# Kernel optimization log

Hardware: AMD Instinct MI355X
Metric: run time of the kernel (lower is better)

## Reference

```python
"""Two-layer interleaved hybrid decoder trunk with adaLN conditioning.

Layer i uses token mixer (i mod 2): 0 = stick-breaking attention, 1 = Griffin RG-LRU recurrent block.
Each layer runs: half-step SwiGLU FFN -> token mixer -> half-step SwiGLU FFN (macaron). Each sub-layer is
pre-RMSNorm'd and modulated by a per-sequence conditioning vector c through adaLN shift / scale / gate.
The trunk ends with one RMSNorm.

Inputs:  x (BATCH, SEQ, D_MODEL) float32, c (BATCH, D_MODEL) float32, plus learned parameters.
Output:  (BATCH, SEQ, D_MODEL).
"""
import jax, jax.numpy as jnp
from jax import lax

D_MODEL = 1024
BATCH = 8
SEQ = 2048
DEPTH = 2

N_MIXERS = 2
SB_HEADS = 16
SB_HEAD_DIM = D_MODEL // SB_HEADS
Q_BLOCK = 128
D_RNN = (D_MODEL * 5) // 4
LRU_BLOCKS = 10
LRU_BLOCK_W = D_RNN // LRU_BLOCKS
CONV_W = 4
LRU_C = 8.0
D_FF = ((8 * D_MODEL // 3 + 127) // 128) * 128
N_SUB = 3
MACARON_W = 0.5
EPS = 1e-6
N_SB_LAYERS = (DEPTH + 1) // 2
N_LRU_LAYERS = DEPTH // 2


def rmsnorm(x, g):
    xf = x.astype(jnp.float32)
    inv = lax.rsqrt(jnp.mean(xf * xf, axis=-1, keepdims=True) + EPS)
    return (xf * inv).astype(x.dtype) * g


def sublayer_input(x, g, mod_j):
    shift, scale, gate = mod_j[:, 0], mod_j[:, 1], mod_j[:, 2]
    h = rmsnorm(x, g) * (1 + scale[:, None, :]) + shift[:, None, :]
    return h, (1 + gate)[:, None, :]


def swiglu(h, w_gu, w_down):
    g, u = jnp.split(h @ w_gu, 2, axis=-1)
    return (jax.nn.silu(g) * u) @ w_down


def stick_breaking_attention(h, w_qkv, w_o):
    B, S, _ = h.shape
    qkv = (h @ w_qkv).reshape(B, S, 3, SB_HEADS, SB_HEAD_DIM)
    qkv = jnp.transpose(qkv, (2, 0, 3, 1, 4)).astype(jnp.float32)
    q = qkv[0] * (SB_HEAD_DIM ** -0.5)
    k, v = qkv[1], qkv[2]
    outs = []
    for blk in range(S // Q_BLOCK):
        t0 = blk * Q_BLOCK
        L = t0 + Q_BLOCK
        z = jnp.einsum('bhqd,bhkd->bhqk', q[:, :, t0:L], k[:, :, :L])
        t_idx = t0 + jnp.arange(Q_BLOCK)
        s_idx = jnp.arange(L)
        mask = s_idx[None, :] < t_idx[:, None]
        log_keep = jnp.where(mask, jax.nn.log_sigmoid(-z), 0.0)
        later = lax.cumsum(log_keep, axis=3, reverse=True) - log_keep
        w = jnp.where(mask, jnp.exp(jax.nn.log_sigmoid(z) + later), 0.0)
        outs.append(jnp.einsum('bhqk,bhkd->bhqd', w, v[:, :, :L]))
    o = jnp.concatenate(outs, axis=2)
    o = jnp.transpose(o, (0, 2, 1, 3)).reshape(B, S, D_MODEL).astype(h.dtype)
    return o @ w_o


def _lin_rec_combine(left, right):
    a1, b1 = left
    a2, b2 = right
    return a1 * a2, a2 * b1 + b2


def rglru_block(h, w_in, conv_w, conv_b, w_r, b_r, w_i, b_i, lam, w_out):
    B, S, _ = h.shape
    gate, xb = jnp.split(h @ w_in, 2, axis=-1)
    xp = jnp.pad(xb, ((0, 0), (CONV_W - 1, 0), (0, 0)))
    xc = conv_b + xp[:, 0:S] * conv_w[0]
    for tap in range(1, CONV_W):
        xc = xc + xp[:, tap:tap + S] * conv_w[tap]
    xblk = xc.reshape(B, S, LRU_BLOCKS, LRU_BLOCK_W)
    r = jax.nn.sigmoid(jnp.einsum('bsnk,nkj->bsnj', xblk, w_r).reshape(B, S, D_RNN) + b_r)
    i = jax.nn.sigmoid(jnp.einsum('bsnk,nkj->bsnj', xblk, w_i).reshape(B, S, D_RNN) + b_i)
    log_a = -LRU_C * r.astype(jnp.float32) * jax.nn.softplus(-lam.astype(jnp.float32))
    a = jnp.exp(log_a)
    b = jnp.sqrt(-jnp.expm1(2.0 * log_a)) * (i * xc).astype(jnp.float32)
    _, hs = lax.associative_scan(_lin_rec_combine, (a, b), axis=1)
    y = jax.nn.gelu(gate) * hs.astype(h.dtype)
    return y @ w_out


def setup_inputs(seed: int = 0) -> dict:
    key = jax.random.key(seed)
    ks = jax.random.split(key, 24)
    D = D_MODEL
    f32 = jnp.float32
    nrm = lambda k, shape, s: jax.random.normal(k, shape, f32) * s
    x = nrm(ks[0], (BATCH, SEQ, D), 1.0)
    c = nrm(ks[1], (BATCH, D), 1.0)
    mod_w = nrm(ks[2], (DEPTH, D, N_SUB * 3 * D), 0.2 * D ** -0.5)
    mod_b = nrm(ks[3], (DEPTH, N_SUB * 3 * D), 0.05)
    norm_g = 1.0 + nrm(ks[4], (DEPTH, N_SUB, D), 0.02)
    ffn_w_gu = nrm(ks[5], (DEPTH, 2, D, 2 * D_FF), D ** -0.5)
    ffn_w_down = nrm(ks[6], (DEPTH, 2, D_FF, D), D_FF ** -0.5)
    sb_w_qkv = nrm(ks[7], (N_SB_LAYERS, D, 3 * D), D ** -0.5)
    sb_w_o = nrm(ks[8], (N_SB_LAYERS, D, D), D ** -0.5)
    lru_w_in = nrm(ks[9], (N_LRU_LAYERS, D, 2 * D_RNN), D ** -0.5)
    lru_conv_w = nrm(ks[10], (N_LRU_LAYERS, CONV_W, D_RNN), CONV_W ** -0.5)
    lru_conv_b = nrm(ks[11], (N_LRU_LAYERS, D_RNN), 0.02)
    lru_w_r = nrm(ks[12], (N_LRU_LAYERS, LRU_BLOCKS, LRU_BLOCK_W, LRU_BLOCK_W), LRU_BLOCK_W ** -0.5)
    lru_b_r = nrm(ks[13], (N_LRU_LAYERS, D_RNN), 0.1)
    lru_w_i = nrm(ks[14], (N_LRU_LAYERS, LRU_BLOCKS, LRU_BLOCK_W, LRU_BLOCK_W), LRU_BLOCK_W ** -0.5)
    lru_b_i = nrm(ks[15], (N_LRU_LAYERS, D_RNN), 0.1)
    a_c = jax.random.uniform(ks[16], (N_LRU_LAYERS, D_RNN), f32, 0.9, 0.999)
    a0 = a_c ** (1.0 / LRU_C)
    lru_lambda = jnp.log(a0) - jnp.log1p(-a0)
    lru_w_out = nrm(ks[17], (N_LRU_LAYERS, D_RNN, D), D_RNN ** -0.5)
    final_norm_g = 1.0 + nrm(ks[18], (D,), 0.02)
    return {"x": x, "c": c, "mod_w": mod_w, "mod_b": mod_b, "norm_g": norm_g,
            "ffn_w_gu": ffn_w_gu, "ffn_w_down": ffn_w_down,
            "sb_w_qkv": sb_w_qkv, "sb_w_o": sb_w_o,
            "lru_w_in": lru_w_in, "lru_conv_w": lru_conv_w, "lru_conv_b": lru_conv_b,
            "lru_w_r": lru_w_r, "lru_b_r": lru_b_r, "lru_w_i": lru_w_i, "lru_b_i": lru_b_i,
            "lru_lambda": lru_lambda, "lru_w_out": lru_w_out, "final_norm_g": final_norm_g}


def reference(x, c, mod_w, mod_b, norm_g, ffn_w_gu, ffn_w_down, sb_w_qkv, sb_w_o,
              lru_w_in, lru_conv_w, lru_conv_b, lru_w_r, lru_b_r, lru_w_i, lru_b_i,
              lru_lambda, lru_w_out, final_norm_g):
    B = x.shape[0]
    c_act = jax.nn.silu(c)
    for layer in range(DEPTH):
        mod = (c_act @ mod_w[layer] + mod_b[layer]).reshape(B, N_SUB, 3, D_MODEL)
        h, g = sublayer_input(x, norm_g[layer, 0], mod[:, 0])
        x = x + MACARON_W * g * swiglu(h, ffn_w_gu[layer, 0], ffn_w_down[layer, 0])
        h, g = sublayer_input(x, norm_g[layer, 1], mod[:, 1])
        j = layer // N_MIXERS
        if layer % N_MIXERS == 0:
            y = stick_breaking_attention(h, sb_w_qkv[j], sb_w_o[j])
        else:
            y = rglru_block(h, lru_w_in[j], lru_conv_w[j], lru_conv_b[j], lru_w_r[j], lru_b_r[j],
                            lru_w_i[j], lru_b_i[j], lru_lambda[j], lru_w_out[j])
        x = x + g * y
        h, g = sublayer_input(x, norm_g[layer, 2], mod[:, 2])
        x = x + MACARON_W * g * swiglu(h, ffn_w_gu[layer, 1], ffn_w_down[layer, 1])
    return rmsnorm(x, final_norm_g)
```

## Files before the change

kernel.hip:

```cpp
#include <hip/hip_runtime.h>
#include <hip/hip_bf16.h>
#include <cstdio>
#include <cstdint>
#include <cmath>

#ifndef PROBE_DUP
#define PROBE_DUP 0
#endif
#ifndef MK_ONE_LAUNCH
#define MK_ONE_LAUNCH 1
#endif

constexpr int BATCH = 8, SEQ = 2048, D = 1024, M = BATCH * SEQ, FF = 2816, NGU = 2 * FF, NQKV = 3 * D, DR = 1280, NIN = 2 * DR, NMOD = 9 * D, NH = 16, HD = 64;
constexpr float RMS_EPS = 1e-6f;
constexpr float LOG2E = 1.4426950408889634f;

__device__ __forceinline__ int opaque_tid() { int t = threadIdx.x; asm volatile("" : "+v"(t)); return t; }


namespace pg8 {
#define PG8_LAS __attribute__((address_space(3)))
typedef unsigned short bf16_t;
typedef short bf16x8 __attribute__((ext_vector_type(8)));
typedef float f32x4 __attribute__((ext_vector_type(4)));
// ... 279 lines not shown
#pragma unroll
    for (int r = 0; r < 16; ++r) {
        const float e0 = __builtin_amdgcn_exp2f(__builtin_fminf(p0[r], 64.f)), e1 = __builtin_amdgcn_exp2f(__builtin_fminf(p1[r], 64.f));
        float kp0 = __builtin_amdgcn_rcpf(1.0f + e0), kp1 = __builtin_amdgcn_rcpf(1.0f + e1);
        float sg0 = e0 * kp0, sg1 = e1 * kp1;
        if (diag) { const int kk = crow(r, hi); if (kk >= qk) { kp0 = 1.f; sg0 = 0.f; } if (kk + 32 >= qk) { kp1 = 1.f; sg1 = 0.f; } }
        k0v[r] = kp0; k1v[r] = kp1; p0[r] = sg0; p1[r] = sg1;
    }
    float R = carry;
#define SBA_GROUP(P, KV, g) do { \
        const float q2 = KV[4 * (g) + 3], q1 = q2 * KV[4 * (g) + 2], q0 = q1 * KV[4 * (g) + 1], gp = q0 * KV[4 * (g)]; \
        const unsigned own = __float_as_uint(gp); auto rr = __builtin_amdgcn_permlane32_swap(own, own, false, false); \
        const float other = __uint_as_float(rr[0] ^ rr[1] ^ own), pairp = __uint_as_float(rr[0]) * __uint_as_float(rr[1]); \
        const float rin = hi ? R : R * other; \
        P[4 * (g) + 3] *= rin; P[4 * (g) + 2] *= rin * q2; P[4 * (g) + 1] *= rin * q1; P[4 * (g)] *= rin * q0; \
        R *= pairp; } while (0)
    SBA_GROUP(p1, k1v, 3); SBA_GROUP(p1, k1v, 2); SBA_GROUP(p1, k1v, 1); SBA_GROUP(p1, k1v, 0);
    SBA_GROUP(p0, k0v, 3); SBA_GROUP(p0, k0v, 2); SBA_GROUP(p0, k0v, 1); SBA_GROUP(p0, k0v, 0);
#undef SBA_GROUP
    carry = R;
}

__device__ __forceinline__ void attn_unit(int b, int h, int qb, const bf16* Q, const bf16* K, const bf16* V, bf16* O, __attribute__((address_space(3))) char* shm) {
    const int tid = opaque_tid(), lane = tid & 63, r32 = lane & 31, hi = lane >> 5; const int wid = __builtin_amdgcn_readfirstlane(tid >> 6);
    const long rowbase = (long)b * SEQ; const int q0 = qb * QB;
    const bf16* Qw = Q + (rowbase + q0 + wid * QBLK) * DM + h * HD;
    const bf16* Kh = K + rowbase * DM + h * HD, * Vh = V + rowbase * DM + h * HD;
    const unsigned lds0 = (unsigned)(uintptr_t)shm;
    const bf16* ksrc = Kh + (long)lane * DM + wid * 8;
    const bf16* vsrc = Vh + (long)(16 * (wid & 3) + (lane >> 2)) * DM + (wid >> 2) * 32 + (lane & 3) * 8;
    const unsigned kdst = lds0 + LDS_K + wid * 1024, vdst = lds0 + LDS_V + wid * 1024;
#define SBA_DMA_K(t, slot) glds16(ksrc + (long)(t) * KVBLK * DM, (unsigned)__builtin_amdgcn_readfirstlane(kdst + (slot)))
#define SBA_DMA_V(t, slot) glds16(vsrc + (long)(t) * KVBLK * DM, (unsigned)__builtin_amdgcn_readfirstlane(vdst + (slot)))
    const int vb0 = (int)(lds0 + LDS_V) + ((lane >> 4) & 1) * 32 + (lane & 3) * 8 + (4 * hi + ((lane & 15) >> 2)) * 64;
    const lds_cptr shm3 = (lds_cptr)shm;
    const int NT = (q0 + QB) / KVBLK;
    SBA_DMA_K(NT - 1, 0); SBA_DMA_V(NT - 1, 0);
    bf16x8 qr[4];
#pragma unroll
    for (int d0 = 0; d0 < 4; ++d0) qr[d0] = *reinterpret_cast<const bf16x8*>(&Qw[(long)r32 * DM + d0 * 16 + hi * 8]);
    f32x16 o[2]; o[0] = f32x16{}; o[1] = f32x16{};
    float carry = 1.0f;
    const int qw0 = q0 + wid * QBLK;
    int slot = 0;
    for (int t = NT - 1; t >= 0; --t) {
        SBA_WAIT_BAR();
        if (t > 0) { SBA_DMA_K(t - 1, slot ^ SLOTB); SBA_DMA_V(t - 1, slot ^ SLOTB); }
        if (64 * t <= qw0) {
            f32x16 p0, p1;
            qkt(p0, p1, shm3 + LDS_K + slot, qr, r32, hi);
            sb_weights(p0, p1, carry, hi, qw0 + r32 - 64 * t, 64 * t + 64 > qw0);
            u32x4 pw0, pw1, pw2, pw3;
            pw0 = (u32x4){cvtpk_s(p0[0], p0[1]), cvtpk_s(p0[2], p0[3]), cvtpk_s(p0[4], p0[5]), cvtpk_s(p0[6], p0[7])};
            pw1 = (u32x4){cvtpk_s(p0[8], p0[9]), cvtpk_s(p0[10], p0[11]), cvtpk_s(p0[12], p0[13]), cvtpk_s(p0[14], p0[15])};
            pw2 = (u32x4){cvtpk_s(p1[0], p1[1]), cvtpk_s(p1[2], p1[3]), cvtpk_s(p1[4], p1[5]), cvtpk_s(p1[6], p1[7])};
            pw3 = (u32x4){cvtpk_s(p1[8], p1[9]), cvtpk_s(p1[10], p1[11]), cvtpk_s(p1[12], p1[13]), cvtpk_s(p1[14], p1[15])};
            __builtin_amdgcn_sched_barrier(0);
            pv(o, vb0 + slot, __builtin_bit_cast(bf16x8, pw0), __builtin_bit_cast(bf16x8, pw1), __builtin_bit_cast(bf16x8, pw2), __builtin_bit_cast(bf16x8, pw3));
        }
        slot ^= SLOTB;
    }
    bf16* Ow = O + (rowbase + q0 + wid * QBLK) * DM + h * HD;
    { __attribute__((address_space(3))) bf16* stg = (__attribute__((address_space(3))) bf16*)(shm3 + LDS_OST) + wid * 2048;
#pragma unroll
      for (int r = 0; r < 16; ++r) { const int orow = crow(r, hi);
#pragma unroll
        for (int d0 = 0; d0 < 2; ++d0) { const unsigned pk = cvtpk_s(o[d0][r], 0.f); stg[orow * 64 + d0 * 32 + r32] = (bf16)(pk & 0xffffu); } }
      asm volatile("s_waitcnt lgkmcnt(0)" ::: "memory");
#pragma unroll
      for (int i = 0; i < 4; ++i) { const int row = i * 8 + (lane >> 3), ch = lane & 7; const u32x4 v = *(const __attribute__((address_space(3))) u32x4*)(stg + row * 64 + ch * 8); *(u32x4*)(Ow + (long)row * DM + ch * 8) = v; } }
    asm volatile("s_waitcnt lgkmcnt(0)\n\ts_barrier" ::: "memory");
#undef SBA_DMA_K
#undef SBA_DMA_V
}
#undef SBA_WAIT_BAR
}

#define GAS __attribute__((address_space(1)))
#define LAS __attribute__((address_space(3)))
typedef unsigned short bf16;
typedef unsigned v4u __attribute__((ext_vector_type(4)));
typedef unsigned v2u __attribute__((ext_vector_type(2)));
typedef float f32x4 __attribute__((ext_vector_type(4)));
typedef short bf16x8 __attribute__((ext_vector_type(8)));
typedef GAS unsigned gu32;
#define RLX_AGENT __ATOMIC_RELAXED, __HIP_MEMORY_SCOPE_AGENT
#define LDS_WAIT() asm volatile("s_waitcnt lgkmcnt(0)" ::: "memory")
#define VM_WAIT() asm volatile("s_waitcnt vmcnt(0)" ::: "memory")
constexpr int NWAVES = 8;

constexpr size_t MiB = 1u << 20;
constexpr size_t WS_CTL = 0, CTL_ZERO_BYTES = 1 * MiB;
constexpr size_t WS_MOD = 1 * MiB;
constexpr size_t WS_SA = 2 * MiB, WS_SB = 3 * MiB;
constexpr size_t WS_WGU = 4 * MiB;
constexpr size_t WS_WDN = 48 * MiB;
constexpr size_t WS_WQKV = 70 * MiB, WS_WO = 76 * MiB, WS_WIN = 78 * MiB, WS_WOUT = 83 * MiB, WS_WRI = 86 * MiB;
constexpr size_t WS_XN = 88 * MiB;
constexpr size_t WS_OV = 120 * MiB;
constexpr size_t WS_ACT = WS_OV, WS_QO = WS_OV, WS_K = WS_OV + 32 * MiB, WS_V = WS_OV + 64 * MiB, WS_GG = WS_OV, WS_XB = WS_OV + 40 * MiB;
constexpr size_t WS_END = 240 * MiB;
constexpr size_t WS_SCR = 256 * MiB, WS_SCR_END = 320 * MiB;
static_assert(WS_WGU + 4 * (size_t)NGU * D * 2 <= WS_WDN && WS_WDN + 4 * (size_t)D * FF * 2 <= WS_WQKV && WS_WQKV + (size_t)NQKV * D * 2 <= WS_WO && WS_WO + (size_t)D * D * 2 <= WS_WIN &&
              WS_WIN + (size_t)NIN * D * 2 <= WS_WOUT && WS_WOUT + (size_t)D * DR * 2 <= WS_WRI && WS_WRI + 10 * 256 * 128 * 2 <= WS_XN && WS_XN + (size_t)M * D * 2 <= WS_OV &&
              WS_ACT + (size_t)M * FF * 2 <= WS_END && WS_V + (size_t)M * D * 2 <= WS_END && WS_XB + (size_t)M * DR * 4 <= WS_END && WS_GG + (size_t)M * DR * 2 <= WS_XB, "d_ws map");
constexpr int CW_BAR = 4096;

constexpr int RING_OFF = 0, RING_BYTES = 131072;
constexpr int LDS_BYTES = 155648;
constexpr int MISC_OFF = LDS_BYTES - 256;

__device__ __forceinline__ unsigned f2bf(float f) { unsigned u = __builtin_bit_cast(unsigned, f); return (u + 0x7fffu + ((u >> 16) & 1u)) >> 16; }
__device__ __forceinline__ unsigned pk2(float lo, float hi) { return f2bf(lo) | (f2bf(hi) << 16); }
__device__ __forceinline__ float bf2f(unsigned short b) { return __builtin_bit_cast(float, (unsigned)b << 16); }

#define XB_TMO      128
#define XB_XCNT(j)  (256  + 64 * (j))
#define XB_XSUB(j)  (1280 + 64 * (j))
#define XB_XGEN(j)  (2304 + 64 * (j))
#define XB_TOP      3328
#define XB_TOPGEN   3392
#define XCD_BAR_WORDS 3456
#define XB_SPIN_CAP (1u << 18)
__device__ __forceinline__ unsigned xb_ld(unsigned* p)              { return __hip_atomic_load(p, __ATOMIC_RELAXED, __HIP_MEMORY_SCOPE_AGENT); }
__device__ __forceinline__ unsigned xb_add(unsigned* p, unsigned v) { return __hip_atomic_fetch_add(p, v, __ATOMIC_RELAXED, __HIP_MEMORY_SCOPE_AGENT); }
__device__ __forceinline__ unsigned xb_xcc_id() { return (unsigned)__builtin_amdgcn_s_getreg((3 << 11) | 20) & 0xFu; }
#define XB_SPIN(cond, bar) do { unsigned _sp = 0; while (cond) { __builtin_amdgcn_s_sleep(1); \
    if ((++_sp & 255u) == 0u) { if (xb_ld(&(bar)[XB_TMO])) break; if (_sp > XB_SPIN_CAP) { atomicAdd(&(bar)[XB_TMO], 1u); break; } } } } while (0)
struct XcdBarrier { unsigned* bar; unsigned x; volatile LAS unsigned* st; };
__device__ __forceinline__ XcdBarrier xcd_barrier_post(unsigned* bar, volatile LAS unsigned* st) {
    XcdBarrier b; b.bar = bar; b.x = xb_xcc_id(); b.st = st;
    if (threadIdx.x == 0) (void)xb_add(&bar[XB_XCNT(b.x)], 1u);
    return b;
}
__device__ __forceinline__ void xcd_barrier_complete(unsigned* bar, unsigned x, unsigned& nloc, unsigned& nx) {
    const unsigned G = gridDim.x * gridDim.y * gridDim.z;
    unsigned sum, cnt, mine, sp = 0u;
    for (;;) {
        sum = 0u; cnt = 0u; mine = 0u;
#pragma unroll
        for (unsigned j = 0; j < 16; ++j) { const unsigned c = xb_ld(&bar[XB_XCNT(j)]); sum += c; cnt += (c > 0u) ? 1u : 0u; mine = (j == x) ? c : mine; }
        if (sum == G) break;
        __builtin_amdgcn_s_sleep(1);
        if ((++sp & 255u) == 0u) { if (xb_ld(&bar[XB_TMO])) break; if (sp > XB_SPIN_CAP) { atomicAdd(&bar[XB_TMO], 1u); break; } }
    }
    nloc = mine > 0u ? mine : 1u; nx = cnt > 0u ? cnt : 1u;
}
__device__ __forceinline__ void xcd_barrier(const XcdBarrier& b) {
    asm volatile("s_waitcnt vmcnt(0)" ::: "memory");
    __syncthreads();
    if (threadIdx.x == 0) {
        GAS unsigned* barg = (GAS unsigned*)b.bar; asm volatile("" : "+s"(barg)); unsigned* bar = (unsigned*)barg;
        __builtin_amdgcn_s_waitcnt(0);
        unsigned nloc = b.st[0], nx = b.st[1];
        if (nloc == 0u) { xcd_barrier_complete(bar, b.x, nloc, nx); b.st[0] = nloc; b.st[1] = nx; }
        const unsigned old = xb_add(&bar[XB_XSUB(b.x)], 1u);
        const unsigned gen = old / nloc;
        if (old + 1u == (gen + 1u) * nloc) {
            __builtin_amdgcn_fence(__ATOMIC_RELEASE, "agent");
            asm volatile("s_waitcnt vmcnt(0)" ::: "memory");
            const unsigned og = xb_add(&bar[XB_TOP], 1u);
            const unsigned tg = og / nx;
            if (og + 1u == (tg + 1u) * nx) xb_add(&bar[XB_TOPGEN], 1u);
            else XB_SPIN(xb_ld(&bar[XB_TOPGEN]) == tg, bar);
            __builtin_amdgcn_fence(__ATOMIC_ACQUIRE, "agent");
            xb_add(&bar[XB_XGEN(b.x)], 1u);
            asm volatile("s_waitcnt vmcnt(0)" ::: "memory");
        } else {
            XB_SPIN(xb_ld(&bar[XB_XGEN(b.x)]) == gen, bar);
            __builtin_amdgcn_fence(__ATOMIC_ACQUIRE, "agent");
            asm volatile("s_waitcnt vmcnt(0)" ::: "memory");
        }
    }
    __syncthreads();
}

struct Args { const float* in[19]; float* out; unsigned char* ws; int ph_lo, ph_hi, use_bar, dup; };

__device__ __forceinline__ float wave_sum(float v) {
#pragma unroll
    for (int o = 1; o < 64; o <<= 1) v += __shfl_xor(v, o);
    return v;
}

__device__ __forceinline__ void tr_tile(const float* src, int lds_, bf16* dst, int ldd, LAS float* scr, int lane) {
#pragma unroll 8
    for (int i = 0; i < 32; ++i) { const int kk = 2 * i + (lane >> 5); scr[kk * 33 + (lane & 31)] = src[(size_t)kk * lds_ + (lane & 31)]; }
    LDS_WAIT(); asm volatile("" ::: "memory");
    const int c = lane & 7;
#pragma unroll
    for (int j = 0; j < 4; ++j) { const int n = (lane >> 3) + 8 * j; const LAS float* s = scr + (8 * c) * 33 + n;
        v4u o; o.x = pk2(s[0 * 33], s[1 * 33]); o.y = pk2(s[2 * 33], s[3 * 33]); o.z = pk2(s[4 * 33], s[5 * 33]); o.w = pk2(s[6 * 33], s[7 * 33]);
        *(GAS v4u*)(dst + (size_t)n * ldd + 8 * c) = o; }
    LDS_WAIT(); asm volatile("" ::: "memory");
}
__device__ __forceinline__ void tr_plain(const float* W, int K, int N, bf16* WT, LAS float* scr, int item, int lane) {
    const int nblk = N / 32, kb = item / nblk, nb = item % nblk, k0 = 64 * kb, n0 = 32 * nb;
    tr_tile(W + (size_t)k0 * N + n0, N, WT + (size_t)n0 * K + k0, K, scr, lane);
}
__device__ __forceinline__ void p0_prologue(const Args& a, unsigned char* ws, LAS unsigned char* lds, int vcu, int G, int tid, int lane, int wave) {
    LAS float* scr = (LAS float*)(lds + wave * 8448);
    const int gw = vcu * NWAVES + wave, NGW = G * NWAVES;
    constexpr int I_GU = (D / 64) * (NGU / 32), I_DN = (FF / 64) * (D / 32), I_QKV = (D / 64) * (NQKV / 32), I_O = (D / 64) * (D / 32), I_IN = (D / 64) * (NIN / 32), I_OUT = (DR / 64) * (D / 32), I_G = 2 * 4;
    constexpr int NITEMS = 4 * I_GU + 4 * I_DN + I_QKV + I_O + I_IN + I_OUT + 20 * I_G;
    for (int it = gw; it < NITEMS; it += NGW) {
        int r = it;
        if (r < 4 * I_GU) {
            const int mat = r / I_GU, item = r % I_GU; const int nblk = NGU / 32, kb = item / nblk, nb = item % nblk, k0 = 64 * kb, n0 = 32 * nb;
            const int isu = n0 >= FF ? 1 : 0, ff0 = n0 - isu * FF, L0 = (ff0 >> 7) * 256 + isu * 128 + (ff0 & 127);
            const float* W = a.in[5] + (size_t)mat * D * NGU; bf16* WT = (bf16*)(ws + WS_WGU) + (size_t)mat * NGU * D;
            tr_tile(W + (size_t)k0 * NGU + n0, NGU, WT + (size_t)L0 * D + k0, D, scr, lane); continue; }
        r -= 4 * I_GU;
        if (r < 4 * I_DN) { const int mat = r / I_DN; tr_plain(a.in[6] + (size_t)mat * FF * D, FF, D, (bf16*)(ws + WS_WDN) + (size_t)mat * D * FF, scr, r % I_DN, lane); continue; }
        r -= 4 * I_DN;
        if (r < I_QKV) { tr_plain(a.in[7], D, NQKV, (bf16*)(ws + WS_WQKV), scr, r, lane); continue; } r -= I_QKV;
        if (r < I_O) { tr_plain(a.in[8], D, D, (bf16*)(ws + WS_WO), scr, r, lane); continue; } r -= I_O;
        if (r < I_IN) { tr_plain(a.in[9], D, NIN, (bf16*)(ws + WS_WIN), scr, r, lane); continue; } r -= I_IN;
        if (r < I_OUT) { tr_plain(a.in[17], DR, D, (bf16*)(ws + WS_WOUT), scr, r, lane); continue; } r -= I_OUT;
        { const int mat = r / I_G, item = r % I_G, n = mat >> 1, isi = mat & 1;
          tr_plain((isi ? a.in[14] : a.in[12]) + (size_t)n * 128 * 128, 128, 128, (bf16*)(ws + WS_WRI) + (size_t)n * 256 * 128 + (size_t)isi * 128 * 128, scr, item, lane); }
    }
    __syncthreads();
    LAS float* ca = (LAS float*)lds;
    LAS float* part = (LAS float*)(lds + 32768);
    for (int i = tid; i < BATCH * D; i += NWAVES * 64) { const int b = i / D, k = i % D; const float c = a.in[1][i]; ca[k * 8 + b] = c * __builtin_amdgcn_rcpf(1.0f + __builtin_amdgcn_exp2f(-c * LOG2E)); }
    __syncthreads();
    float* MOD = (float*)(ws + WS_MOD);
    for (int ch = vcu; ch < 2 * NMOD / 72; ch += G) {
        const int g0 = ch * 72, l = g0 / NMOD, j0 = g0 % NMOD;
        const float* W = a.in[2] + (size_t)l * D * NMOD + j0;
        const int rs = lane / 18, cg = lane % 18;
        f32x4 acc[8];
#pragma unroll
        for (int b = 0; b < 8; ++b) acc[b] = (f32x4){0.f, 0.f, 0.f, 0.f};
        if (rs < 3) {
#pragma unroll 4
            for (int i = 0; i < 43; ++i) { const int kl = 3 * i + rs; if (kl < 128) { const int k = wave * 128 + kl;
                const f32x4 w = *(const f32x4*)(W + (size_t)k * NMOD + 4 * cg);
                const f32x4 c0 = *(const LAS f32x4*)(ca + k * 8), c1 = *(const LAS f32x4*)(ca + k * 8 + 4);
                acc[0] += w * c0[0]; acc[1] += w * c0[1]; acc[2] += w * c0[2]; acc[3] += w * c0[3]; acc[4] += w * c1[0]; acc[5] += w * c1[1]; acc[6] += w * c1[2]; acc[7] += w * c1[3]; } }
#pragma unroll
            for (int b = 0; b < 8; ++b) *(LAS f32x4*)(part + ((wave * 3 + rs) * 8 + b) * 72 + 4 * cg) = acc[b];
        }
        __syncthreads();
        for (int o = tid; o < 8 * 72; o += NWAVES * 64) { const int b = o / 72, j = o % 72; float s = a.in[3][(size_t)l * NMOD + j0 + j];
#pragma unroll
            for (int p = 0; p < 24; ++p) s += part[(p * 8 + b) * 72 + j];
            MOD[((size_t)l * BATCH + b) * NMOD + j0 + j] = s; }
        __syncthreads();
    }
}

__device__ __forceinline__ void norm_mod_phase(const float* x, const float* g, const float* shift, const float* scale, bf16* XN, int vcu, int G, int lane, int wave) {
    const int gw = vcu * NWAVES + wave, NGW = G * NWAVES;
    for (int blk = gw; blk < M / 8; blk += NGW) {
        const int row0 = blk * 8, b = row0 / SEQ;
        f32x4 gs[4], sh[4];
#pragma unroll
        for (int j = 0; j < 4; ++j) { const int c = 4 * lane + 256 * j; gs[j] = *(const f32x4*)(g + c) * (*(const f32x4*)(scale + (size_t)b * NMOD + c) + 1.0f); sh[j] = *(const f32x4*)(shift + (size_t)b * NMOD + c); }
#pragma unroll 2
        for (int r = 0; r < 8; ++r) {
            const f32x4* xr = (const f32x4*)(x + (size_t)(row0 + r) * D) + lane;
            f32x4 v[4]; float s = 0.f;
#pragma unroll
            for (int j = 0; j < 4; ++j) { v[j] = xr[64 * j]; s += (v[j].x * v[j].x + v[j].y * v[j].y) + (v[j].z * v[j].z + v[j].w * v[j].w); }
            const float inv = 1.0f / sqrtf(wave_sum(s) * (1.f / D) + RMS_EPS);
            v2u* o8 = (v2u*)(XN + (size_t)(row0 + r) * D) + lane;
#pragma unroll
            for (int j = 0; j < 4; ++j) { const f32x4 h = v[j] * inv * gs[j] + sh[j]; v2u w; w.x = pk2(h.x, h.y); w.y = pk2(h.z, h.w); o8[64 * j] = w; }
        }
    }
}
__device__ __forceinline__ void final_norm_phase(const float* x, const float* g, float* out, int vcu, int G, int lane, int wave) {
    const int gw = vcu * NWAVES + wave, NGW = G * NWAVES;
    f32x4 gs[4];
#pragma unroll
    for (int j = 0; j < 4; ++j) gs[j] = *(const f32x4*)(g + 4 * lane + 256 * j);
    for (int row = gw; row < M; row += NGW) {
        const f32x4* xr = (const f32x4*)(x + (size_t)row * D) + lane;
        f32x4 v[4]; float s = 0.f;
#pragma unroll
        for (int j = 0; j < 4; ++j) { v[j] = xr[64 * j]; s += (v[j].x * v[j].x + v[j].y * v[j].y) + (v[j].z * v[j].z + v[j].w * v[j].w); }
        const float inv = 1.0f / sqrtf(wave_sum(s) * (1.f / D) + RMS_EPS);
        f32x4* o = (f32x4*)(out + (size_t)row * D) + lane;
#pragma unroll
        for (int j = 0; j < 4; ++j) o[64 * j] = v[j] * inv * gs[j];
    }
}

namespace lru {
constexpr int WSTR = 272;
constexpr int OFF_W = 0;
constexpr int OFF_XT = OFF_W + 256 * WSTR;
constexpr int OFF_AT = OFF_XT + 35 * 512;
constexpr int OFF_XC = OFF_AT + 32 * WSTR;
constexpr int OFF_A = OFF_XC + 32 * 512;
constexpr int OFF_B = OFF_A + 32 * 512;
constexpr int OFF_P = OFF_B + 32 * 512;
constexpr int LDS_END = OFF_P + 8 * 512;
static_assert(LDS_END <= MISC_OFF, "lru LDS map");
#define LRU_SYNC() asm volatile("s_waitcnt lgkmcnt(0)\n\ts_barrier" ::: "memory")

template <int PASS> __device__ __forceinline__ void lru_pass(const Args& a, unsigned char* ws, bf16* Yout, LAS unsigned char* lds, int id0, int id1, int tid, int lane, int wave) {
    float* XB = (float*)(ws + WS_XB); const bf16* GG = (const bf16*)(ws + WS_GG); float* SA = (float*)(ws + WS_SA); float* SB = (float*)(ws + WS_SB);
    LAS float* XT = (LAS float*)(lds + OFF_XT); LAS float* XC = (LAS float*)(lds + OFF_XC); LAS float* Aa = (LAS float*)(lds + OFF_A); LAS float* Bb = (LAS float*)(lds + OFF_B); LAS float* P = (LAS float*)(lds + OFF_P);
    int ncur = -1;
    for (int id = id0; id < id1; ++id) {
        const int n = id >> 7, chunk = id & 127;
        const int seq0 = (chunk >> 4) * SEQ;
        const float* xcol = XB + n * 128;
#define LRU_LOADX(dst, r0_) do { _Pragma("unroll") for (int q = 0; q < 3; ++q) { const int i = tid + 512 * q; dst[q] = (f32x4){0.f, 0.f, 0.f, 0.f}; \
            if (i < 35 * 32) { const int grow = (r0_) - 3 + (i >> 5); if (grow >= seq0) dst[q] = *(const f32x4*)(xcol + (size_t)grow * DR + 4 * (i & 31)); } } } while (0)
#define LRU_STOREX(src) do { _Pragma("unroll") for (int q = 0; q < 3; ++q) { const int i = tid + 512 * q; if (i < 35 * 32) *(LAS f32x4*)(XT + (i >> 5) * 128 + 4 * (i & 31)) = src[q]; } } while (0)
        f32x4 xr[3]; v4u gcur = (v4u){0u, 0u, 0u, 0u}, gnext = (v4u){0u, 0u, 0u, 0u};
        const int yrow = tid >> 4, yc8 = (tid & 15) * 8;
        LRU_LOADX(xr, chunk * 128);
        if (PASS == 2) gcur = *(const v4u*)(GG + (size_t)(chunk * 128 + yrow) * DR + n * 128 + yc8);
        if (n != ncur) {
            const bf16* Wg = (const bf16*)(ws + WS_WRI) + (size_t)n * 256 * 128;
            for (int i = tid; i < 256 * 16; i += NWAVES * 64) { const int row = i >> 4, c16 = i & 15; *(LAS v4u*)(lds + OFF_W + row * WSTR + c16 * 16) = *(const v4u*)(Wg + row * 128 + c16 * 8); }
            if (tid < 128) { const int ch = n * 128 + tid;
                P[0 * 128 + tid] = a.in[10][0 * DR + ch]; P[1 * 128 + tid] = a.in[10][1 * DR + ch]; P[2 * 128 + tid] = a.in[10][2 * DR + ch]; P[3 * 128 + tid] = a.in[10][3 * DR + ch];
                P[4 * 128 + tid] = a.in[11][ch]; P[5 * 128 + tid] = a.in[13][ch] * LOG2E; P[6 * 128 + tid] = a.in[15][ch] * LOG2E; P[7 * 128 + tid] = 8.0f * log1pf(expf(-a.in[16][ch])); }
            ncur = n;
        }
        float h = 0.f, Ac = 1.f;
        if (PASS == 2 && tid < 128) { const int cs = chunk & 15, c0 = chunk - cs;
            for (int c = 0; c < cs; ++c) { const size_t idx = (size_t)(c0 + c) * DR + n * 128 + tid; h = SA[idx] * h + SB[idx]; } }
        LRU_STOREX(xr);
        LRU_LOADX(xr, chunk * 128 + 32);
        __syncthreads();
#pragma unroll 1
        for (int sub = 0; sub < 4; ++sub) {
            const int r0 = chunk * 128 + sub * 32;
            if (PASS == 2 && sub < 3) gnext = *(const v4u*)(GG + (size_t)(r0 + 32 + yrow) * DR + n * 128 + yc8);
            { const int row = tid >> 4, c8 = (tid & 15) * 8; float xc[8];
#pragma unroll
              for (int e = 0; e < 8; ++e) { const int ch = c8 + e; float s = P[4 * 128 + ch];
#pragma unroll
                  for (int tap = 0; tap < 4; ++tap) s += XT[(row + tap) * 128 + ch] * P[tap * 128 + ch];
                  xc[e] = s; }
              *(LAS f32x4*)(XC + row * 128 + c8) = (f32x4){xc[0], xc[1], xc[2], xc[3]}; *(LAS f32x4*)(XC + row * 128 + c8 + 4) = (f32x4){xc[4], xc[5], xc[6], xc[7]};
              v4u o; o.x = pk2(xc[0], xc[1]); o.y = pk2(xc[2], xc[3]); o.z = pk2(xc[4], xc[5]); o.w = pk2(xc[6], xc[7]);
              *(LAS v4u*)(lds + OFF_AT + row * WSTR + c8 * 2) = o; }
            LRU_SYNC();
            if (sub < 3) { LRU_STOREX(xr); if (sub < 2) LRU_LOADX(xr, r0 + 64); }
            { const int rg = wave & 1, cq = wave >> 1, fr = lane & 15, fq = lane >> 4;
              f32x4 acc[4];
#pragma unroll
              for (int t = 0; t < 4; ++t) acc[t] = (f32x4){0.f, 0.f, 0.f, 0.f};
#pragma unroll
              for (int ks = 0; ks < 4; ++ks) { const bf16x8 af = *(const LAS bf16x8*)(lds + OFF_AT + (16 * rg + fr) * WSTR + (32 * ks + 8 * fq) * 2);
#pragma unroll
                  for (int t = 0; t < 4; ++t) { const int orow = (t >> 1) * 128 + 32 * cq + 16 * (t & 1) + fr; const bf16x8 bfg = *(const LAS bf16x8*)(lds + OFF_W + orow * WSTR + (32 * ks + 8 * fq) * 2);
                      acc[t] = __builtin_amdgcn_mfma_f32_16x16x32_bf16(bfg, af, acc[t], 0, 0, 0); } }
              const int row = 16 * rg + fr;
#pragma unroll
              for (int tt = 0; tt < 2; ++tt) { const int ch0 = 32 * cq + 16 * tt + 4 * fq;
                  const f32x4 br = *(const LAS f32x4*)(P + 5 * 128 + ch0), bi = *(const LAS f32x4*)(P + 6 * 128 + ch0), sp = *(const LAS f32x4*)(P + 7 * 128 + ch0), xcv = *(const LAS f32x4*)(XC + row * 128 + ch0);
                  f32x4 av, bv;
#pragma unroll
                  for (int e = 0; e < 4; ++e) {
                      const float r = __builtin_amdgcn_rcpf(1.0f + __builtin_amdgcn_exp2f(-(acc[tt][e] * LOG2E + br[e]))), ig = __builtin_amdgcn_rcpf(1.0f + __builtin_amdgcn_exp2f(-(acc[2 + tt][e] * LOG2E + bi[e])));
                      const float la = -r * sp[e], aa = __builtin_amdgcn_exp2f(la * LOG2E), t = 2.0f * la;
                      const float em_small = -t * (1.0f + t * (0.5f + t * (0.16666667f + t * (0.041666668f + t * 0.0083333338f)))), em = (t > -0.25f) ? em_small : (1.0f - aa * aa);
                      av[e] = aa; bv[e] = __builtin_amdgcn_sqrtf(em) * (ig * xcv[e]); }
                  *(LAS f32x4*)(Aa + row * 128 + ch0) = av; *(LAS f32x4*)(Bb + row * 128 + ch0) = bv; } }
            LRU_SYNC();
            if (tid < 128) {
                float av[32], bv[32];
#pragma unroll
                for (int r = 0; r < 32; ++r) { av[r] = Aa[r * 128 + tid]; bv[r] = Bb[r * 128 + tid]; }
#pragma unroll
                for (int r = 0; r < 32; ++r) { h = av[r] * h + bv[r]; Ac *= av[r]; bv[r] = h; }
                if (PASS == 2) {
#pragma unroll
                    for (int r = 0; r < 32; ++r) Bb[r * 128 + tid] = bv[r]; } }
            if (PASS == 2) {
                LRU_SYNC();
                const LAS float* hp = Bb + yrow * 128 + yc8; const f32x4 h0 = *(const LAS f32x4*)hp, h1 = *(const LAS f32x4*)(hp + 4);
                v4u o;
                o.x = pk2(bf2f((unsigned short)(gcur.x & 0xffffu)) * h0[0], bf2f((unsigned short)(gcur.x >> 16)) * h0[1]); o.y = pk2(bf2f((unsigned short)(gcur.y & 0xffffu)) * h0[2], bf2f((unsigned short)(gcur.y >> 16)) * h0[3]);
                o.z = pk2(bf2f((unsigned short)(gcur.z & 0xffffu)) * h1[0], bf2f((unsigned short)(gcur.z >> 16)) * h1[1]); o.w = pk2(bf2f((unsigned short)(gcur.w & 0xffffu)) * h1[2], bf2f((unsigned short)(gcur.w >> 16)) * h1[3]);
                *(v4u*)(Yout + (size_t)(r0 + yrow) * DR + n * 128 + yc8) = o;
                gcur = gnext;
            }
        }
        if (PASS == 1 && tid < 128) { const size_t idx = (size_t)chunk * DR + n * 128 + tid; SA[idx] = Ac; SB[idx] = h; }
        __syncthreads();
#undef LRU_LOADX
#undef LRU_STOREX
    }
}
#undef LRU_SYNC
}

enum { PH_PROLOGUE = 0, PH_NORM, PH_GU, PH_DOWN, PH_QKV, PH_ATTN, PH_WO, PH_WIN, PH_LRU1, PH_LRU2, PH_WOUT, PH_FINAL };
constexpr int NPHASES = 23;
__constant__ unsigned char PH_KIND[NPHASES] = { PH_PROLOGUE,
    PH_NORM, PH_GU, PH_DOWN,  PH_NORM, PH_QKV, PH_ATTN, PH_WO,            PH_NORM, PH_GU, PH_DOWN,
    PH_NORM, PH_GU, PH_DOWN,  PH_NORM, PH_WIN, PH_LRU1, PH_LRU2, PH_WOUT, PH_NORM, PH_GU, PH_DOWN,
    PH_FINAL };
__constant__ unsigned char PH_LAYER[NPHASES] = { 0, 0,0,0, 0,0,0,0, 0,0,0, 1,1,1, 1,1,1,1,1, 1,1,1, 1 };
__constant__ unsigned char PH_SUB[NPHASES]   = { 0, 0,0,0, 1,1,1,1, 2,2,2, 0,0,0, 1,1,1,1,1, 2,2,2, 0 };

__global__ void __launch_bounds__(NWAVES * 64, 2) fwd_kernel(Args args) {
    extern __shared__ __attribute__((aligned(16))) unsigned char lds_raw[];
    LAS unsigned char* lds = (LAS unsigned char*)lds_raw;
    volatile LAS unsigned* MISC = (volatile LAS unsigned*)(lds + MISC_OFF);
    const int tid0 = threadIdx.x;
    const int G = gridDim.x; const int bx = blockIdx.x; const int vcu = (G % 8 == 0) ? (bx % 8) * (G / 8) + bx / 8 : bx;
    unsigned char* ws0 = args.ws;
    gu32* ctl = (gu32*)(ws0 + WS_CTL);
    for (int u = tid0; u < 64; u += NWAVES * 64) MISC[u] = 0u;
    __syncthreads();
    XcdBarrier bar; bar.bar = (unsigned*)(ctl + CW_BAR); bar.x = 0; bar.st = nullptr;
    if (args.use_bar) bar = xcd_barrier_post((unsigned*)(ctl + CW_BAR), MISC + 8);

    float* X = args.out;

    for (int ph = args.ph_lo; ph < args.ph_hi; ++ph) {
        const int kind = PH_KIND[ph], l = PH_LAYER[ph], sub = PH_SUB[ph];
        const int reps = ((args.dup >> kind) & 1) ? 2 : 1;
        for (int rep = 0; rep < reps; ++rep) {
        int tid = tid0; asm volatile("" : "+v"(tid)); GAS unsigned char* wsg = (GAS unsigned char*)ws0; asm volatile("" : "+s"(wsg)); unsigned char* ws = (unsigned char*)wsg;
        const int lane = tid & 63, wave = __builtin_amdgcn_readfirstlane(tid >> 6);
        float* MOD = (float*)(ws + WS_MOD); bf16* XN = (bf16*)(ws + WS_XN);
        const float* modl = MOD + (size_t)l * BATCH * NMOD + (size_t)sub * 3 * D;
        const int fidx = l * 2 + (sub == 2 ? 1 : 0);
        const bool dry = rep + 1 < reps;
        if (kind == PH_PROLOGUE) {
            p0_prologue(args, ws, lds, vcu, G, tid, lane, wave);
        } else if (kind == PH_NORM) {
            const float* xin = (ph == 1) ? args.in[0] : X;
            norm_mod_phase(xin, args.in[4] + (size_t)(l * 3 + sub) * D, modl, modl + D, XN, vcu, G, lane, wave);
        } else if (kind == PH_GU) {
            pg8::Gemm g{XN, (const bf16*)(ws + WS_WGU) + (size_t)fidx * NGU * D, M, NGU, D}; pg8::StaticOrder S; S.init(M, NGU, G, bx);
            pg8::EpiSwiglu E{(bf16*)(ws + WS_ACT), FF};
            pg8::gemm_phase<pg8::EpiSwiglu, pg8::StaticOrder, true, true>(lds + RING_OFF, g, S, E);
        } else if (kind == PH_DOWN || kind == PH_WO || kind == PH_WOUT) {
            const bf16* A; const bf16* Bt; int K; float mw;
            if (kind == PH_DOWN) { A = (const bf16*)(ws + WS_ACT); Bt = (const bf16*)(ws + WS_WDN) + (size_t)fidx * D * FF; K = FF; mw = 0.5f; }
            else if (kind == PH_WO) { A = (const bf16*)(ws + WS_QO); Bt = (const bf16*)(ws + WS_WO); K = D; mw = 1.0f; }
            else { A = (const bf16*)(ws + WS_GG); Bt = (const bf16*)(ws + WS_WOUT); K = DR; mw = 1.0f; }
            const float* base = (ph == 3) ? args.in[0] : X;
            pg8::Gemm g{A, Bt, M, D, K}; pg8::StaticOrder S; S.init(M, D, G, bx);
            pg8::EpiResid E{base, dry ? (float*)(ws + WS_SCR) : X, D, modl + 2 * D, NMOD, mw};
            pg8::gemm_phase<pg8::EpiResid, pg8::StaticOrder, true, true>(lds + RING_OFF, g, S, E);
        } else if (kind == PH_QKV) {
            pg8::Gemm g{XN, (const bf16*)(ws + WS_WQKV), M, NQKV, D}; pg8::StaticOrder S; S.init(M, NQKV, G, bx);
            pg8::EpiQKV E{(bf16*)(ws + WS_QO), D, D, (size_t)(WS_K - WS_QO) / 2, 0.125f * LOG2E};
            pg8::gemm_phase<pg8::EpiQKV, pg8::StaticOrder, true, true>(lds + RING_OFF, g, S, E);
        } else if (kind == PH_ATTN) {
            const sba::bf16* Qp = (const sba::bf16*)(ws + WS_QO); const sba::bf16* Kp = (const sba::bf16*)(ws + WS_K); const sba::bf16* Vp = (const sba::bf16*)(ws + WS_V);
            sba::bf16* Op = (sba::bf16*)(ws + (dry ? WS_SCR : WS_QO));
            if (G == 256) {
                const int bh = vcu >> 1, hf = vcu & 1;
                for (int i = 0; i < 4; ++i) { const int qb = (i == 0) ? 7 - hf : (i == 1) ? hf : (i == 2) ? 5 - hf : 2 + hf;
                    sba::attn_unit(bh / NH, bh % NH, qb, Qp, Kp, Vp, Op, (LAS char*)(lds + RING_OFF)); }
            } else {
                for (int it = vcu; it < BATCH * NH * 8; it += G) sba::attn_unit((it >> 3) / NH, (it >> 3) % NH, it & 7, Qp, Kp, Vp, Op, (LAS char*)(lds + RING_OFF));
            }
        } else if (kind == PH_WIN) {
            pg8::Gemm g{XN, (const bf16*)(ws + WS_WIN), M, NIN, D}; pg8::StaticOrder S; S.init(M, NIN, G, bx);
            pg8::EpiLruIn E{(bf16*)(ws + WS_GG), (float*)(ws + WS_XB), DR};
            pg8::gemm_phase<pg8::EpiLruIn, pg8::StaticOrder, true, true>(lds + RING_OFF, g, S, E);
        } else if (kind == PH_LRU1) {
            { const int upw = (1280 + G - 1) / G, id0 = vcu * upw, id1 = (id0 + upw < 1280) ? id0 + upw : 1280; lru::lru_pass<1>(args, ws, nullptr, lds, id0, id1, tid, lane, wave); }
        } else if (kind == PH_LRU2) {
            { const int upw = (1280 + G - 1) / G, id0 = vcu * upw, id1 = (id0 + upw < 1280) ? id0 + upw : 1280; lru::lru_pass<2>(args, ws, (bf16*)(ws + (dry ? WS_SCR : WS_GG)), lds, id0, id1, tid, lane, wave); }
        } else {
            final_norm_phase(X, args.in[18], dry ? (float*)(ws + WS_SCR) : X, vcu, G, lane, wave);
        }
        if (dry) xcd_barrier(bar);
        }
        if (ph + 1 < args.ph_hi) xcd_barrier(bar);
    }
}

extern "C" void kernel_launch(void* const* d_in, const int* in_sizes, int n_in, void* d_out, int out_size, void* d_ws, size_t ws_size, hipStream_t stream) {
    static int grid = 0;
    if (grid == 0) {
        if (n_in != 19 || in_sizes[0] != M * D || out_size != M * D || ws_size < WS_SCR_END) { fprintf(stderr, "kernel_launch: unexpected shapes (n_in %d, in0 %d, out %d, ws %zu); nothing launched\n", n_in, n_in > 0 ? in_sizes[0] : -1, out_size, ws_size); grid = -1; return; }
        int dev = 0, cus = 0, per_cu = 0;
        if (hipGetDevice(&dev) != hipSuccess || hipDeviceGetAttribute(&cus, hipDeviceAttributeMultiprocessorCount, dev) != hipSuccess) { fprintf(stderr, "kernel_launch: device query failed\n"); grid = -1; return; }
        if (hipFuncSetAttribute((const void*)fwd_kernel, hipFuncAttributeMaxDynamicSharedMemorySize, LDS_BYTES) != hipSuccess) { fprintf(stderr, "kernel_launch: hipFuncSetAttribute failed\n"); grid = -1; return; }
        if (hipOccupancyMaxActiveBlocksPerMultiprocessor(&per_cu, (const void*)fwd_kernel, NWAVES * 64, LDS_BYTES) != hipSuccess || per_cu < 1)
            fprintf(stderr, "kernel_launch: note: occupancy query reports %d workgroups per CU\n", per_cu);
        (void)hipGetLastError();
        grid = cus;
    }
    if (grid < 0) return;
    if (hipMemsetAsync((char*)d_ws + WS_CTL, 0, CTL_ZERO_BYTES, stream) != hipSuccess) { fprintf(stderr, "kernel_launch: hipMemsetAsync failed\n"); return; }
    Args a{};
    for (int i = 0; i < 19; ++i) a.in[i] = (const float*)d_in[i];
    a.out = (float*)d_out; a.ws = (unsigned char*)d_ws; a.dup = PROBE_DUP;
#if MK_ONE_LAUNCH
    a.ph_lo = 0; a.ph_hi = NPHASES; a.use_bar = 1;
    hipLaunchKernelGGL(fwd_kernel, dim3(grid), dim3(NWAVES * 64), LDS_BYTES, stream, a);
#else
    for (int ph = 0; ph < NPHASES; ++ph) { a.ph_lo = ph; a.ph_hi = ph + 1; a.use_bar = 0;
        hipLaunchKernelGGL(fwd_kernel, dim3(grid), dim3(NWAVES * 64), LDS_BYTES, stream, a); }
#endif
    const hipError_t le = hipPeekAtLastError();
    if (le != hipSuccess) fprintf(stderr, "kernel_launch: launch failed: %s\n", hipGetErrorName(le));
}
```

Measured before the change: 1.933 ms.

## Software-pipeline LRU chunk loads across chunks and carry scan state

The LRU scan pass now prefetches input rows and gate values for all four sub-blocks of a chunk into registers and loads the next chunk's data while the current one computes, instead of restarting loads at every chunk boundary. In pass 2 the carried state h is reused between consecutive chunks, and the prefix over earlier chunks is recomputed only at a work-range start or a channel-block change, using unrolled parallel loads. Phase-table lookups become wave-uniform through readfirstlane, and per-phase locals are moved into each branch. In exchange, register pressure rises from the larger prefetch buffers, which may lower occupancy or cause spills.

```diff
diff --git a/kernel.hip b/kernel.hip
--- a/kernel.hip
+++ b/kernel.hip
@@ -605,38 +605,49 @@
 #define LRU_SYNC() asm volatile("s_waitcnt lgkmcnt(0)\n\ts_barrier" ::: "memory")
 
 template <int PASS> __device__ __forceinline__ void lru_pass(const Args& a, unsigned char* ws, bf16* Yout, LAS unsigned char* lds, int id0, int id1, int tid, int lane, int wave) {
-    float* XB = (float*)(ws + WS_XB); const bf16* GG = (const bf16*)(ws + WS_GG); float* SA = (float*)(ws + WS_SA); float* SB = (float*)(ws + WS_SB);
+    const float* XB = (const float*)(ws + WS_XB); const bf16* GG = (const bf16*)(ws + WS_GG); float* SA = (float*)(ws + WS_SA); float* SB = (float*)(ws + WS_SB);
     LAS float* XT = (LAS float*)(lds + OFF_XT); LAS float* XC = (LAS float*)(lds + OFF_XC); LAS float* Aa = (LAS float*)(lds + OFF_A); LAS float* Bb = (LAS float*)(lds + OFF_B); LAS float* P = (LAS float*)(lds + OFF_P);
-    int ncur = -1;
+    const int yrow = tid >> 4, yc8 = (tid & 15) * 8;
+#define LRU_LOADX(dst, id_, sub_) do { const int idt = (id_); if (idt < id1) { const int nt = idt >> 7, ct = idt & 127, s0t = (ct >> 4) * SEQ, r0t = ct * 128 + 32 * (sub_); \
+        _Pragma("unroll") for (int q = 0; q < 3; ++q) { const int i = tid + 512 * q; dst[q] = (f32x4){0.f, 0.f, 0.f, 0.f}; \
+            if (i < 35 * 32) { const int grow = r0t - 3 + (i >> 5); if (grow >= s0t) dst[q] = *(const f32x4*)(XB + (size_t)grow * DR + nt * 128 + 4 * (i & 31)); } } } } while (0)
+#define LRU_STOREX(src) do { _Pragma("unroll") for (int q = 0; q < 3; ++q) { const int i = tid + 512 * q; if (i < 35 * 32) *(LAS f32x4*)(XT + (i >> 5) * 128 + 4 * (i & 31)) = src[q]; } } while (0)
+#define LRU_LOADG(dst, id_, sub_) do { const int idt = (id_); if (PASS == 2 && idt < id1) { const int nt = idt >> 7, ct = idt & 127; dst = *(const v4u*)(GG + (size_t)(ct * 128 + 32 * (sub_) + yrow) * DR + nt * 128 + yc8); } } while (0)
+    f32x4 xr[4][3]; v4u gr[4];
+#pragma unroll
+    for (int s = 0; s < 4; ++s) { gr[s] = (v4u){0u, 0u, 0u, 0u};
+#pragma unroll
+        for (int q = 0; q < 3; ++q) xr[s][q] = (f32x4){0.f, 0.f, 0.f, 0.f}; }
+    if (id0 >= id1) return;
+#pragma unroll
+    for (int s = 0; s < 4; ++s) { LRU_LOADX(xr[s], id0, s); LRU_LOADG(gr[s], id0, s); }
+    LRU_STOREX(xr[0]); LRU_LOADX(xr[0], id0 + 1, 0);
+    int ncur = -1; float h = 0.f, Ac = 1.f;
     for (int id = id0; id < id1; ++id) {
         const int n = id >> 7, chunk = id & 127;
-        const int seq0 = (chunk >> 4) * SEQ;
-        const float* xcol = XB + n * 128;
-#define LRU_LOADX(dst, r0_) do { _Pragma("unroll") for (int q = 0; q < 3; ++q) { const int i = tid + 512 * q; dst[q] = (f32x4){0.f, 0.f, 0.f, 0.f}; \
-            if (i < 35 * 32) { const int grow = (r0_) - 3 + (i >> 5); if (grow >= seq0) dst[q] = *(const f32x4*)(xcol + (size_t)grow * DR + 4 * (i & 31)); } } } while (0)
-#define LRU_STOREX(src) do { _Pragma("unroll") for (int q = 0; q < 3; ++q) { const int i = tid + 512 * q; if (i < 35 * 32) *(LAS f32x4*)(XT + (i >> 5) * 128 + 4 * (i & 31)) = src[q]; } } while (0)
-        f32x4 xr[3]; v4u gcur = (v4u){0u, 0u, 0u, 0u}, gnext = (v4u){0u, 0u, 0u, 0u};
-        const int yrow = tid >> 4, yc8 = (tid & 15) * 8;
-        LRU_LOADX(xr, chunk * 128);
-        if (PASS == 2) gcur = *(const v4u*)(GG + (size_t)(chunk * 128 + yrow) * DR + n * 128 + yc8);
         if (n != ncur) {
             const bf16* Wg = (const bf16*)(ws + WS_WRI) + (size_t)n * 256 * 128;
             for (int i = tid; i < 256 * 16; i += NWAVES * 64) { const int row = i >> 4, c16 = i & 15; *(LAS v4u*)(lds + OFF_W + row * WSTR + c16 * 16) = *(const v4u*)(Wg + row * 128 + c16 * 8); }
             if (tid < 128) { const int ch = n * 128 + tid;
                 P[0 * 128 + tid] = a.in[10][0 * DR + ch]; P[1 * 128 + tid] = a.in[10][1 * DR + ch]; P[2 * 128 + tid] = a.in[10][2 * DR + ch]; P[3 * 128 + tid] = a.in[10][3 * DR + ch];
                 P[4 * 128 + tid] = a.in[11][ch]; P[5 * 128 + tid] = a.in[13][ch] * LOG2E; P[6 * 128 + tid] = a.in[15][ch] * LOG2E; P[7 * 128 + tid] = 8.0f * log1pf(expf(-a.in[16][ch])); }
-            ncur = n;
-        }
-        float h = 0.f, Ac = 1.f;
-        if (PASS == 2 && tid < 128) { const int cs = chunk & 15, c0 = chunk - cs;
-            for (int c = 0; c < cs; ++c) { const size_t idx = (size_t)(c0 + c) * DR + n * 128 + tid; h = SA[idx] * h + SB[idx]; } }
-        LRU_STOREX(xr);
-        LRU_LOADX(xr, chunk * 128 + 32);
-        __syncthreads();
-#pragma unroll 1
+        }
+        if (PASS == 1) { h = 0.f; Ac = 1.f; }
+        else if (tid < 128) { const int cs = chunk & 15, c0 = chunk - cs;
+            if (cs == 0) h = 0.f;
+            else if (id == id0 || n != ncur) {
+                float sa[15], sb[15];
+#pragma unroll
+                for (int c = 0; c < 15; ++c) { const size_t idx = (size_t)(c0 + (c < cs ? c : 0)) * DR + n * 128 + tid; sa[c] = SA[idx]; sb[c] = SB[idx]; }
+                h = 0.f;
+#pragma unroll
+                for (int c = 0; c < 15; ++c) if (c < cs) h = sa[c] * h + sb[c];
+            } }
+        ncur = n;
+        LRU_SYNC();
+#pragma unroll
         for (int sub = 0; sub < 4; ++sub) {
             const int r0 = chunk * 128 + sub * 32;
-            if (PASS == 2 && sub < 3) gnext = *(const v4u*)(GG + (size_t)(r0 + 32 + yrow) * DR + n * 128 + yc8);
             { const int row = tid >> 4, c8 = (tid & 15) * 8; float xc[8];
 #pragma unroll
               for (int e = 0; e < 8; ++e) { const int ch = c8 + e; float s = P[4 * 128 + ch];
@@ -647,7 +658,7 @@
               v4u o; o.x = pk2(xc[0], xc[1]); o.y = pk2(xc[2], xc[3]); o.z = pk2(xc[4], xc[5]); o.w = pk2(xc[6], xc[7]);
               *(LAS v4u*)(lds + OFF_AT + row * WSTR + c8 * 2) = o; }
             LRU_SYNC();
-            if (sub < 3) { LRU_STOREX(xr); if (sub < 2) LRU_LOADX(xr, r0 + 64); }
+            LRU_STOREX(xr[(sub + 1) & 3]); LRU_LOADX(xr[(sub + 1) & 3], id + 1 + (sub == 3 ? 1 : 0), (sub + 1) & 3);
             { const int rg = wave & 1, cq = wave >> 1, fr = lane & 15, fq = lane >> 4;
               f32x4 acc[4];
 #pragma unroll
@@ -682,30 +693,31 @@
             if (PASS == 2) {
                 LRU_SYNC();
                 const LAS float* hp = Bb + yrow * 128 + yc8; const f32x4 h0 = *(const LAS f32x4*)hp, h1 = *(const LAS f32x4*)(hp + 4);
-                v4u o;
-                o.x = pk2(bf2f((unsigned short)(gcur.x & 0xffffu)) * h0[0], bf2f((unsigned short)(gcur.x >> 16)) * h0[1]); o.y = pk2(bf2f((unsigned short)(gcur.y & 0xffffu)) * h0[2], bf2f((unsigned short)(gcur.y >> 16)) * h0[3]);
-                o.z = pk2(bf2f((unsigned short)(gcur.z & 0xffffu)) * h1[0], bf2f((unsigned short)(gcur.z >> 16)) * h1[1]); o.w = pk2(bf2f((unsigned short)(gcur.w & 0xffffu)) * h1[2], bf2f((unsigned short)(gcur.w >> 16)) * h1[3]);
+                const v4u g = gr[sub]; v4u o;
+                o.x = pk2(bf2f((unsigned short)(g.x & 0xffffu)) * h0[0], bf2f((unsigned short)(g.x >> 16)) * h0[1]); o.y = pk2(bf2f((unsigned short)(g.y & 0xffffu)) * h0[2], bf2f((unsigned short)(g.y >> 16)) * h0[3]);
+                o.z = pk2(bf2f((unsigned short)(g.z & 0xffffu)) * h1[0], bf2f((unsigned short)(g.z >> 16)) * h1[1]); o.w = pk2(bf2f((unsigned short)(g.w & 0xffffu)) * h1[2], bf2f((unsigned short)(g.w >> 16)) * h1[3]);
                 *(v4u*)(Yout + (size_t)(r0 + yrow) * DR + n * 128 + yc8) = o;
-                gcur = gnext;
+                LRU_LOADG(gr[sub], id + 1, sub);
             }
         }
         if (PASS == 1 && tid < 128) { const size_t idx = (size_t)chunk * DR + n * 128 + tid; SA[idx] = Ac; SB[idx] = h; }
-        __syncthreads();
+    }
+    LRU_SYNC();
 #undef LRU_LOADX
 #undef LRU_STOREX
-    }
+#undef LRU_LOADG
 }
 #undef LRU_SYNC
 }
 
 enum { PH_PROLOGUE = 0, PH_NORM, PH_GU, PH_DOWN, PH_QKV, PH_ATTN, PH_WO, PH_WIN, PH_LRU1, PH_LRU2, PH_WOUT, PH_FINAL };
 constexpr int NPHASES = 23;
-__constant__ unsigned char PH_KIND[NPHASES] = { PH_PROLOGUE,
+__constant__ int PH_KIND[NPHASES] = { PH_PROLOGUE,
     PH_NORM, PH_GU, PH_DOWN,  PH_NORM, PH_QKV, PH_ATTN, PH_WO,            PH_NORM, PH_GU, PH_DOWN,
     PH_NORM, PH_GU, PH_DOWN,  PH_NORM, PH_WIN, PH_LRU1, PH_LRU2, PH_WOUT, PH_NORM, PH_GU, PH_DOWN,
     PH_FINAL };
-__constant__ unsigned char PH_LAYER[NPHASES] = { 0, 0,0,0, 0,0,0,0, 0,0,0, 1,1,1, 1,1,1,1,1, 1,1,1, 1 };
-__constant__ unsigned char PH_SUB[NPHASES]   = { 0, 0,0,0, 1,1,1,1, 2,2,2, 0,0,0, 1,1,1,1,1, 2,2,2, 0 };
+__constant__ int PH_LAYER[NPHASES] = { 0, 0,0,0, 0,0,0,0, 0,0,0, 1,1,1, 1,1,1,1,1, 1,1,1, 1 };
+__constant__ int PH_SUB[NPHASES]   = { 0, 0,0,0, 1,1,1,1, 2,2,2, 0,0,0, 1,1,1,1,1, 2,2,2, 0 };
 
 __global__ void __launch_bounds__(NWAVES * 64, 2) fwd_kernel(Args args) {
     extern __shared__ __attribute__((aligned(16))) unsigned char lds_raw[];
@@ -723,25 +735,28 @@
     float* X = args.out;
 
     for (int ph = args.ph_lo; ph < args.ph_hi; ++ph) {
-        const int kind = PH_KIND[ph], l = PH_LAYER[ph], sub = PH_SUB[ph];
+        const int kind = __builtin_amdgcn_readfirstlane(PH_KIND[ph]), l = __builtin_amdgcn_readfirstlane(PH_LAYER[ph]), sub = __builtin_amdgcn_readfirstlane(PH_SUB[ph]);
         const int reps = ((args.dup >> kind) & 1) ? 2 : 1;
         for (int rep = 0; rep < reps; ++rep) {
-        int tid = tid0; asm volatile("" : "+v"(tid)); GAS unsigned char* wsg = (GAS unsigned char*)ws0; asm volatile("" : "+s"(wsg)); unsigned char* ws = (unsigned char*)wsg;
-        const int lane = tid & 63, wave = __builtin_amdgcn_readfirstlane(tid >> 6);
-        float* MOD = (float*)(ws + WS_MOD); bf16* XN = (bf16*)(ws + WS_XN);
-        const float* modl = MOD + (size_t)l * BATCH * NMOD + (size_t)sub * 3 * D;
+#define PHASE_LOCALS int tid = tid0; asm volatile("" : "+v"(tid)); GAS unsigned char* wsg = (GAS unsigned char*)ws0; asm volatile("" : "+s"(wsg)); unsigned char* ws = (unsigned char*)wsg; \
+        const int lane = tid & 63, wave = __builtin_amdgcn_readfirstlane(tid >> 6); float* MOD = (float*)(ws + WS_MOD); bf16* XN = (bf16*)(ws + WS_XN); \
+        const float* modl = MOD + (size_t)l * BATCH * NMOD + (size_t)sub * 3 * D; (void)lane; (void)wave; (void)XN; (void)modl; (void)tid;
         const int fidx = l * 2 + (sub == 2 ? 1 : 0);
         const bool dry = rep + 1 < reps;
         if (kind == PH_PROLOGUE) {
+            PHASE_LOCALS
             p0_prologue(args, ws, lds, vcu, G, tid, lane, wave);
         } else if (kind == PH_NORM) {
+            PHASE_LOCALS
             const float* xin = (ph == 1) ? args.in[0] : X;
             norm_mod_phase(xin, args.in[4] + (size_t)(l * 3 + sub) * D, modl, modl + D, XN, vcu, G, lane, wave);
         } else if (kind == PH_GU) {
+            PHASE_LOCALS
             pg8::Gemm g{XN, (const bf16*)(ws + WS_WGU) + (size_t)fidx * NGU * D, M, NGU, D}; pg8::StaticOrder S; S.init(M, NGU, G, bx);
             pg8::EpiSwiglu E{(bf16*)(ws + WS_ACT), FF};
             pg8::gemm_phase<pg8::EpiSwiglu, pg8::StaticOrder, true, true>(lds + RING_OFF, g, S, E);
         } else if (kind == PH_DOWN || kind == PH_WO || kind == PH_WOUT) {
+            PHASE_LOCALS
             const bf16* A; const bf16* Bt; int K; float mw;
             if (kind == PH_DOWN) { A = (const bf16*)(ws + WS_ACT); Bt = (const bf16*)(ws + WS_WDN) + (size_t)fidx * D * FF; K = FF; mw = 0.5f; }
             else if (kind == PH_WO) { A = (const bf16*)(ws + WS_QO); Bt = (const bf16*)(ws + WS_WO); K = D; mw = 1.0f; }
@@ -751,10 +766,12 @@
             pg8::EpiResid E{base, dry ? (float*)(ws + WS_SCR) : X, D, modl + 2 * D, NMOD, mw};
             pg8::gemm_phase<pg8::EpiResid, pg8::StaticOrder, true, true>(lds + RING_OFF, g, S, E);
         } else if (kind == PH_QKV) {
+            PHASE_LOCALS
             pg8::Gemm g{XN, (const bf16*)(ws + WS_WQKV), M, NQKV, D}; pg8::StaticOrder S; S.init(M, NQKV, G, bx);
             pg8::EpiQKV E{(bf16*)(ws + WS_QO), D, D, (size_t)(WS_K - WS_QO) / 2, 0.125f * LOG2E};
             pg8::gemm_phase<pg8::EpiQKV, pg8::StaticOrder, true, true>(lds + RING_OFF, g, S, E);
         } else if (kind == PH_ATTN) {
+            PHASE_LOCALS
             const sba::bf16* Qp = (const sba::bf16*)(ws + WS_QO); const sba::bf16* Kp = (const sba::bf16*)(ws + WS_K); const sba::bf16* Vp = (const sba::bf16*)(ws + WS_V);
             sba::bf16* Op = (sba::bf16*)(ws + (dry ? WS_SCR : WS_QO));
             if (G == 256) {
@@ -765,14 +782,18 @@
                 for (int it = vcu; it < BATCH * NH * 8; it += G) sba::attn_unit((it >> 3) / NH, (it >> 3) % NH, it & 7, Qp, Kp, Vp, Op, (LAS char*)(lds + RING_OFF));
             }
         } else if (kind == PH_WIN) {
+            PHASE_LOCALS
             pg8::Gemm g{XN, (const bf16*)(ws + WS_WIN), M, NIN, D}; pg8::StaticOrder S; S.init(M, NIN, G, bx);
             pg8::EpiLruIn E{(bf16*)(ws + WS_GG), (float*)(ws + WS_XB), DR};
             pg8::gemm_phase<pg8::EpiLruIn, pg8::StaticOrder, true, true>(lds + RING_OFF, g, S, E);
         } else if (kind == PH_LRU1) {
+            PHASE_LOCALS
             { const int upw = (1280 + G - 1) / G, id0 = vcu * upw, id1 = (id0 + upw < 1280) ? id0 + upw : 1280; lru::lru_pass<1>(args, ws, nullptr, lds, id0, id1, tid, lane, wave); }
         } else if (kind == PH_LRU2) {
+            PHASE_LOCALS
             { const int upw = (1280 + G - 1) / G, id0 = vcu * upw, id1 = (id0 + upw < 1280) ? id0 + upw : 1280; lru::lru_pass<2>(args, ws, (bf16*)(ws + (dry ? WS_SCR : WS_GG)), lds, id0, id1, tid, lane, wave); }
         } else {
+            PHASE_LOCALS
             final_norm_phase(X, args.in[18], dry ? (float*)(ws + WS_SCR) : X, vcu, G, lane, wave);
         }
         if (dry) xcd_barrier(bar);
```

Measured after the change: 1.921 ms. Within noise of the previous version (-0.6%).
